# Kernel optimization log

Hardware: AMD Instinct MI355X
Metric: run time of the kernel (lower is better)

Reference implementation:

```python
"""Hybrid interleaved decoder trunk: 4 layers, layer i uses token mixer (i mod 3).

Mixers: 0 = HGRN2 gated linear recurrence with state expansion (chunkwise),
        1 = mLSTM matrix memory with exponential input gate and max stabiliser (chunkwise-parallel),
        2 = sliding-window (128) grouped-query attention with ALiBi, QK-norm and learned sinks (banded blocks).
Each layer (macaron):
  h = x + 1/2 * SwiGLU_1(RMSNorm(x))
  h = h + Mixer_{i mod 3}(RMSNorm(h))
  h = h + 1/2 * SwiGLU_2(RMSNorm(h))
  x = h + sigmoid(RMSNorm(h) W_gate) * (p[i] W_ple)
Inputs: x (BATCH, SEQ, D_MODEL), p (DEPTH, BATCH, SEQ, 256), stacked weights.
Output: (BATCH, SEQ, D_MODEL).
"""
import jax, jax.numpy as jnp
from jax import lax

D_MODEL = 1024
BATCH = 1
SEQ = 16384
DEPTH = 4

N_MIXERS = 3
PLE_DIM = 256
D_FF = 2816
EPS = 1e-6
HG_HEADS = 8
HG_DK = D_MODEL // HG_HEADS
HG_DV = D_MODEL // HG_HEADS
HG_CHUNK = 64
ML_HEADS = 4
ML_DQK = D_MODEL // 2 // ML_HEADS
ML_DV = D_MODEL // ML_HEADS
ML_CHUNK = 64
ML_GATE_CAP = 15.0
SW_HEADS = 16
SW_KV_HEADS = 4
SW_GROUP = SW_HEADS // SW_KV_HEADS
SW_HD = 64
WINDOW = 128
SW_BLOCK = 128
N_A = (DEPTH + 2) // 3
N_B = (DEPTH + 1) // 3
N_C = DEPTH // 3


def rmsnorm(x, gain):
    xf = x.astype(jnp.float32)
    y = xf * lax.rsqrt(jnp.mean(xf * xf, axis=-1, keepdims=True) + EPS)
    return (y * gain.astype(jnp.float32)).astype(x.dtype)


def swiglu(x, w_gu, w_down):
    g, u = jnp.split(x @ w_gu, 2, axis=-1)
    return (jax.nn.silu(g) * u) @ w_down


def to_chunks(t, L):
    B, T, H, d = t.shape
    return t.reshape(B, T // L, L, H, d).transpose(1, 0, 3, 2, 4)


def from_chunks(t):
    N, B, H, L, d = t.shape
    return t.transpose(1, 0, 3, 2, 4).reshape(B, N * L, H, d)


def gate_chunks(t, L):
    B, T, H = t.shape
    return t.reshape(B, T // L, L, H).transpose(1, 0, 3, 2)


def alibi_slopes(n_heads):
    return jnp.asarray([2.0 ** (-8.0 * (h + 1) / n_heads) for h in range(n_heads)], jnp.float32)


def hgrn2_mixer(x, lb, w_in, g_norm, w_out):
    """x (B,T,D) normalised; lb (D,) lower bound of the forget gate."""
    B, T, _ = x.shape
    q, f, i, og = jnp.split(x @ w_in, 4, axis=-1)
    q = jax.nn.silu(q).astype(jnp.float32)
    f = f.astype(jnp.float32)
    lb = lb.astype(jnp.float32)
    log_f = jnp.logaddexp(jnp.log(lb), jnp.log1p(-lb) + jax.nn.log_sigmoid(f))
    k = (1.0 - lb) * jax.nn.sigmoid(-f)
    L = HG_CHUNK
    qc = to_chunks(q.reshape(B, T, HG_HEADS, HG_DK), L)
    kc = to_chunks(k.reshape(B, T, HG_HEADS, HG_DK), L)
    gc = to_chunks(log_f.reshape(B, T, HG_HEADS, HG_DK), L)
    vc = to_chunks(i.astype(jnp.float32).reshape(B, T, HG_HEADS, HG_DV), L)
    causal = jnp.tril(jnp.ones((L, L), bool))

    def step(S, inp):
        q_, k_, v_, g_ = inp
        b = jnp.cumsum(g_, axis=2)
        o_inter = jnp.einsum('bhtk,bhkv->bhtv', q_ * jnp.exp(b), S)
        diff = b[:, :, :, None, :] - b[:, :, None, :, :]
        decay = jnp.exp(jnp.where(causal[:, :, None], diff, -jnp.inf))
        A = jnp.einsum('bhtk,bhsk,bhtsk->bhts', q_, k_, decay)
        o_intra = jnp.einsum('bhts,bhsv->bhtv', A, v_)
        b_last = b[:, :, -1:, :]
        S_new = jnp.exp(b_last[:, :, 0, :])[..., None] * S + jnp.einsum(
            'bhsk,bhsv->bhkv', k_ * jnp.exp(b_last - b), v_)
        return S_new, o_inter + o_intra

    S0 = jnp.zeros((B, HG_HEADS, HG_DK, HG_DV), jnp.float32)
    _, o = lax.scan(step, S0, (qc, kc, vc, gc))
    o = rmsnorm(from_chunks(o), g_norm)
    o = o.reshape(B, T, D_MODEL).astype(x.dtype) * jax.nn.silu(og)
    return o @ w_out


def mlstm_mixer(x, w_qkvo, w_if, b_if, norm_g, w_out):
    B, T, _ = x.shape
    dqk_all = ML_HEADS * ML_DQK
    q, k, v, og = jnp.split(x @ w_qkvo, [dqk_all, 2 * dqk_all, 2 * dqk_all + D_MODEL], axis=-1)
    gates = (x @ w_if).astype(jnp.float32) + b_if.astype(jnp.float32)
    gates = ML_GATE_CAP * jnp.tanh(gates / ML_GATE_CAP)
    ig, fg = jnp.split(gates, 2, axis=-1)
    lf = jax.nn.log_sigmoid(fg)
    L = ML_CHUNK
    qc = to_chunks(q.astype(jnp.float32).reshape(B, T, ML_HEADS, ML_DQK), L)
    kc = to_chunks(k.astype(jnp.float32).reshape(B, T, ML_HEADS, ML_DQK), L) * (ML_DQK ** -0.5)
    vc = to_chunks(v.astype(jnp.float32).reshape(B, T, ML_HEADS, ML_DV), L)
    ic = gate_chunks(ig, L)
    fc = gate_chunks(lf, L)
    causal = jnp.tril(jnp.ones((L, L), bool))

    def step(carry, inp):
        C, n, m = carry
        q_, k_, v_, i_, f_ = inp
        b = jnp.cumsum(f_, axis=-1)
        log_intra = jnp.where(causal, b[..., :, None] - b[..., None, :] + i_[..., None, :], -jnp.inf)
        log_inter = b + m[..., None]
        m_t = jnp.maximum(jnp.max(log_intra, axis=-1), log_inter)
        w_intra = jnp.exp(log_intra - m_t[..., None])
        w_inter = jnp.exp(log_inter - m_t)
        scores = jnp.einsum('bhtk,bhsk->bhts', q_, k_) * w_intra
        num = w_inter[..., None] * jnp.einsum('bhtk,bhkv->bhtv', q_, C) + jnp.einsum('bhts,bhsv->bhtv', scores, v_)
        den = w_inter * jnp.einsum('bhtk,bhk->bht', q_, n) + jnp.sum(scores, axis=-1)
        h = num / jnp.maximum(jnp.abs(den), jnp.exp(-m_t))[..., None]
        b_L = b[..., -1]
        log_state = b_L + m
        log_src = b_L[..., None] - b + i_
        m_new = jnp.maximum(log_state, jnp.max(log_src, axis=-1))
        w_src = jnp.exp(log_src - m_new[..., None])
        decay = jnp.exp(log_state - m_new)
        C_new = decay[..., None, None] * C + jnp.einsum('bhsk,bhsv->bhkv', k_ * w_src[..., None], v_)
        n_new = decay[..., None] * n + jnp.einsum('bhs,bhsk->bhk', w_src, k_)
        return (C_new, n_new, m_new), h

    carry0 = (jnp.zeros((B, ML_HEADS, ML_DQK, ML_DV), jnp.float32),
              jnp.zeros((B, ML_HEADS, ML_DQK), jnp.float32),
              jnp.zeros((B, ML_HEADS), jnp.float32))
    _, h = lax.scan(step, carry0, (qc, kc, vc, ic, fc))
    h = rmsnorm(from_chunks(h), norm_g.reshape(ML_HEADS, ML_DV))
    h = h.reshape(B, T, D_MODEL).astype(x.dtype) * jax.nn.sigmoid(og)
    return h @ w_out


def swa_mixer(x, w_qkv, q_gain, k_gain, sinks, w_o):
    B, T, _ = x.shape
    nq = SW_HEADS * SW_HD
    nk = SW_KV_HEADS * SW_HD
    q, k, v = jnp.split(x @ w_qkv, [nq, nq + nk], axis=-1)
    q = rmsnorm(q.reshape(B, T, SW_HEADS, SW_HD), q_gain)
    k = rmsnorm(k.reshape(B, T, SW_KV_HEADS, SW_HD), k_gain)
    v = v.reshape(B, T, SW_KV_HEADS, SW_HD)
    nb = T // SW_BLOCK
    qb = q.reshape(B, nb, SW_BLOCK, SW_KV_HEADS, SW_GROUP, SW_HD)

    def band(t):
        tb = t.reshape(B, nb, SW_BLOCK, SW_KV_HEADS, SW_HD)
        prev = jnp.pad(tb, ((0, 0), (1, 0), (0, 0), (0, 0), (0, 0)))[:, :-1]
        return jnp.concatenate([prev, tb], axis=2)

    kk, vv = band(k), band(v)
    s = jnp.einsum('bnqkgd,bnskd->bnkgqs', qb, kk).astype(jnp.float32) * (SW_HD ** -0.5)
    qpos = jnp.arange(SW_BLOCK)
    kpos = jnp.arange(2 * SW_BLOCK) - SW_BLOCK
    dist = (qpos[:, None] - kpos[None, :]).astype(jnp.float32)
    blk_start = jnp.arange(nb) * SW_BLOCK
    valid = (dist >= 0) & (dist < WINDOW) & ((blk_start[:, None, None] + kpos[None, None, :]) >= 0)
    slopes = alibi_slopes(SW_HEADS).reshape(SW_KV_HEADS, SW_GROUP)
    s = s - slopes[:, :, None, None] * dist
    s = jnp.where(valid[None, :, None, None], s, -jnp.inf)
    sink = jnp.broadcast_to(sinks.astype(jnp.float32).reshape(SW_KV_HEADS, SW_GROUP)[:, :, None, None],
                            s.shape[:-1] + (1,))
    probs = jax.nn.softmax(jnp.concatenate([s, sink], axis=-1), axis=-1)[..., :-1]
    o = jnp.einsum('bnkgqs,bnskd->bnqkgd', probs.astype(vv.dtype), vv).reshape(B, T, nq)
    return o @ w_o


def setup_inputs(seed: int = 0) -> dict:
    key = jax.random.key(seed)
    ks = jax.random.split(key, 24)
    f32 = jnp.float32

    def nrm(k, shape, fan_in):
        return jax.random.normal(k, shape, f32) * (fan_in ** -0.5)

    D = D_MODEL
    b_if = jnp.concatenate([
        0.1 * jax.random.normal(ks[11], (N_B, ML_HEADS), f32),
        jnp.linspace(3.0, 6.0, ML_HEADS, dtype=f32)[None, :] + 0.1 * jax.random.normal(ks[12], (N_B, ML_HEADS), f32),
    ], axis=-1)
    return {
        "x": jax.random.normal(ks[0], (BATCH, SEQ, D), f32),
        "p": jax.random.normal(ks[1], (DEPTH, BATCH, SEQ, PLE_DIM), f32),
        "norm_gains": 1.0 + 0.02 * jax.random.normal(ks[2], (DEPTH, 4, D), f32),
        "w_ffn_gu": nrm(ks[3], (DEPTH, 2, D, 2 * D_FF), D),
        "w_ffn_down": nrm(ks[4], (DEPTH, 2, D_FF, D), D_FF),
        "w_ple_gate": nrm(ks[5], (DEPTH, D, D), D),
        "w_ple_proj": nrm(ks[6], (DEPTH, PLE_DIM, D), PLE_DIM),
        "hg_lower_bounds": 0.5 * jax.random.normal(ks[7], (DEPTH, D), f32),
        "hg_w_in": nrm(ks[8], (N_A, D, 4 * D), D),
        "hg_g_norm": 1.0 + 0.02 * jax.random.normal(ks[9], (N_A, HG_DV), f32),
        "hg_w_out": nrm(ks[10], (N_A, D, D), D),
        "ml_w_qkvo": nrm(ks[13], (N_B, D, 2 * ML_HEADS * ML_DQK + 2 * D), D),
        "ml_w_if": nrm(ks[14], (N_B, D, 2 * ML_HEADS), D),
        "ml_b_if": b_if,
        "ml_norm": 1.0 + 0.02 * jax.random.normal(ks[15], (N_B, D), f32),
        "ml_w_out": nrm(ks[16], (N_B, D, D), D),
        "sw_w_qkv": nrm(ks[17], (N_C, D, (SW_HEADS + 2 * SW_KV_HEADS) * SW_HD), D),
        "sw_q_norm": 1.0 + 0.02 * jax.random.normal(ks[18], (N_C, SW_HD), f32),
        "sw_k_norm": 1.0 + 0.02 * jax.random.normal(ks[19], (N_C, SW_HD), f32),
        "sw_sinks": 0.5 * jax.random.normal(ks[20], (N_C, SW_HEADS), f32),
        "sw_w_o": nrm(ks[21], (N_C, SW_HEADS * SW_HD, D), SW_HEADS * SW_HD),
    }


def reference(x, p, norm_gains, w_ffn_gu, w_ffn_down, w_ple_gate, w_ple_proj,
              hg_lower_bounds, hg_w_in, hg_g_norm, hg_w_out,
              ml_w_qkvo, ml_w_if, ml_b_if, ml_norm, ml_w_out,
              sw_w_qkv, sw_q_norm, sw_k_norm, sw_sinks, sw_w_o):
    lbs = jnp.cumsum(jax.nn.softmax(hg_lower_bounds.astype(jnp.float32), axis=0), axis=0)
    lbs = lbs - lbs[0:1]
    for layer in range(DEPTH):
        g = norm_gains[layer]
        h = x + 0.5 * swiglu(rmsnorm(x, g[0]), w_ffn_gu[layer, 0], w_ffn_down[layer, 0])
        xn = rmsnorm(h, g[1])
        kind = layer % N_MIXERS
        j = layer // N_MIXERS
        if kind == 0:
            mix = hgrn2_mixer(xn, lbs[layer], hg_w_in[j], hg_g_norm[j], hg_w_out[j])
        elif kind == 1:
            mix = mlstm_mixer(xn, ml_w_qkvo[j], ml_w_if[j], ml_b_if[j], ml_norm[j], ml_w_out[j])
        else:
            mix = swa_mixer(xn, sw_w_qkv[j], sw_q_norm[j], sw_k_norm[j], sw_sinks[j], sw_w_o[j])
        h = h + mix
        h = h + 0.5 * swiglu(rmsnorm(h, g[2]), w_ffn_gu[layer, 1], w_ffn_down[layer, 1])
        gate = jax.nn.sigmoid(rmsnorm(h, g[3]) @ w_ple_gate[layer])
        x = h + gate * (p[layer] @ w_ple_proj[layer])
    return x
```

## Files before the change

### kernel.hip

```cpp
#include <hip/hip_runtime.h>
#include <hip/hip_cooperative_groups.h>
#include <cstdio>
#include <cstdint>
namespace cg = cooperative_groups;
namespace pg8 {
#define PG8_LAS __attribute__((address_space(3)))
typedef unsigned short bf16_t;
typedef short bf16x8 __attribute__((ext_vector_type(8)));
typedef float f32x4 __attribute__((ext_vector_type(4)));
typedef unsigned u32x4 __attribute__((ext_vector_type(4)));
constexpr int BM = 256, BK = 64, HALF = 128, HTB = HALF * BK * 2  , STAGE_BYTES = 8 * HTB, NXCD = 8, WGM = 2;

__host__ __device__ __forceinline__ int lds_byte(int r, int c) { const int st = (r >> 4) * 2 + (c >> 5), rr = r & 15, cc = c & 31, ob = rr * 64 + cc * 2; return st * 1024 + (ob ^ (((ob >> 9) & 1) << 5)); }
__host__ __device__ __forceinline__ void stage_rc(int b, int& R, int& C) { const int st = b / 1024, sb = b % 1024, swz = sb ^ (((sb >> 9) & 1) << 5); R = (st >> 1) * 16 + swz / 64; C = (st & 1) * 32 + (swz % 64) / 2; }
__host__ __device__ __forceinline__ int perm32(int rho) { const int n = rho >> 4, i = rho & 15; return 8 * (i >> 2) + 4 * n + (i & 3); }

struct Unit { int pm, pn; };
struct Gemm { const bf16_t* A; const bf16_t* Bt; int M, N, K; };

struct StaticOrder {
    int nM, nN, nwg, G, c;
    __host__ __device__ void init(int M, int N, int G_, int c_) { nM = M / BM; nN = N / BM; nwg = nM * nN; G = G_; c = c_; }
    __host__ __device__ bool next(int i, Unit& u) const {
        const long L = (long)i * G + c; if (L >= nwg) return false;
        int wgid = (int)L; { const int q = nwg / NXCD, r = nwg % NXCD, xcd = wgid % NXCD, off = wgid / NXCD; wgid = (xcd < r ? xcd * (q + 1) : r * (q + 1) + (xcd - r) * q) + off; }
        const int nig = WGM * nN, gid = wgid / nig, fm = gid * WGM, gsz = (nM - fm) < WGM ? (nM - fm) : WGM;
        u.pm = fm + ((wgid % nig) % gsz); u.pn = (wgid % nig) / gsz; return true;
    }
    __device__ __forceinline__ void a_ready(const Unit&) const {}
    __device__ __forceinline__ void done(const Unit&) const {}
};

__device__ __forceinline__ unsigned cvt_pk_bf16(float lo, float hi) { unsigned r; asm volatile("v_cvt_pk_bf16_f32 %0, %1, %2" : "=v"(r) : "v"(lo), "v"(hi)); return r; }
typedef float f32x2 __attribute__((ext_vector_type(2)));
template <class Epi, class Sched, bool ALIGN_EPI = false, bool SP2 = false>
__device__ __forceinline__ void gemm_phase(PG8_LAS unsigned char* lds, const Gemm g, const Sched& S, const Epi& E) {
    int tid_l = threadIdx.x; asm volatile("" : "+v"(tid_l));
    const int tid = tid_l, wid = __builtin_amdgcn_readfirstlane(tid >> 6), lane = tid & 63, wr = wid >> 2, wc = wid & 3, fr = lane & 15, fq = lane >> 4;
    const int K = g.K, nt = K / BK;
    unsigned voffA[2], voffB[2];
#pragma unroll
    for (int i = 0; i < 2; ++i) { int R, C; stage_rc(tid * 16 + i * 8192, R, C); const int Rb = Epi::PERM ? ((R & ~31) + perm32(R & 31)) : R;
        voffA[i] = (unsigned)(R * K + C) * 2u; voffB[i] = (unsigned)(Rb * K + C) * 2u; }
    const size_t kstep = (size_t)(BK * 2);
    const size_t hstep = (size_t)HALF * K * 2;
    const size_t tstep = 2 * hstep;
    const unsigned ldsw = (unsigned)wid * 1024u;
    const int aoff = lds_byte(wr * 64 + fr, fq * 8), boff = lds_byte(wc * 32 + fr, fq * 8);
#define PG8_SA(b, h) (((b) * 2 + (h)) * HTB)
#define PG8_SB(b, h) ((4 + (b) * 2 + (h)) * HTB)
#define PG8_STAGE(bufoff, gbase, voff) do { _Pragma("unroll") for (int _i = 0; _i < 2; ++_i) \
        __builtin_amdgcn_global_load_lds((const unsigned*)((const char*)(gbase) + (voff)[_i]), (PG8_LAS unsigned*)(lds + (bufoff) + ldsw + _i * 8192), 16, 0, 0); } while (0)
#define PG8_LDA(dst, b, h) do { _Pragma("unroll") for (int m = 0; m < 4; ++m) _Pragma("unroll") for (int k = 0; k < 2; ++k) dst[m][k] = *(const PG8_LAS bf16x8*)(lds + PG8_SA(b, h) + aoff + m * 2048 + k * 1024); } while (0)
#define PG8_LDB(dst, b, h) do { _Pragma("unroll") for (int n = 0; n < 2; ++n) _Pragma("unroll") for (int k = 0; k < 2; ++k) dst[n][k] = *(const PG8_LAS bf16x8*)(lds + PG8_SB(b, h) + boff + n * 2048 + k * 1024); } while (0)
#define PG8_MMA(ai, bj, At, Bt) do { __builtin_amdgcn_s_setprio(1); _Pragma("unroll") for (int m = 0; m < 4; ++m) _Pragma("unroll") for (int n = 0; n < 2; ++n) _Pragma("unroll") for (int k = 0; k < 2; ++k) \
        acc[ai][bj][m][n] = __builtin_amdgcn_mfma_f32_16x16x32_bf16(Bt[n][k], At[m][k], acc[ai][bj][m][n], 0, 0, 0); __builtin_amdgcn_s_setprio(0); } while (0)
#define PG8_WAIT_V(n) asm volatile("s_waitcnt vmcnt(" #n ")" ::: "memory")
#define PG8_WAIT_L(n) asm volatile("s_waitcnt lgkmcnt(" #n ")" ::: "memory")
#define PG8_BAR __builtin_amdgcn_s_barrier()
#define PG8_SCHED __builtin_amdgcn_sched_barrier(0)
    Unit cur, nxt; int ui = 0; float epre[8];
    if (!S.next(0, cur)) return;
    f32x4 acc[2][2][4][2];
#pragma unroll
// ... 141 lines not shown
struct XcdBarrier {
    unsigned* bar; unsigned x;
    volatile LAS unsigned* st;
};

__device__ __forceinline__ XcdBarrier xcd_barrier_post(unsigned* bar, volatile LAS unsigned* st) {
    XcdBarrier b; b.bar = bar; b.x = xb_xcc_id(); b.st = st;
    if (threadIdx.x == 0) (void)xb_add(&bar[XB_XCNT(b.x)], 1u);
    return b;
}
__device__ __forceinline__ void xcd_barrier_complete(unsigned* bar, unsigned x, unsigned& nloc, unsigned& nx) {
    const unsigned G = gridDim.x * gridDim.y * gridDim.z;
    unsigned sum, cnt, mine, sp = 0u;
    for (;;) {
        sum = 0u; cnt = 0u; mine = 0u;
#pragma unroll
        for (unsigned j = 0; j < 16; ++j) { const unsigned c = xb_ld(&bar[XB_XCNT(j)]); sum += c; cnt += (c > 0u) ? 1u : 0u; mine = (j == x) ? c : mine; }
        if (sum == G) break;
        __builtin_amdgcn_s_sleep(1);
        if ((++sp & 255u) == 0u) { if (xb_ld(&bar[XB_TMO])) break; if (sp > XB_SPIN_CAP) { atomicAdd(&bar[XB_TMO], 1u); break; } }
    }
    nloc = mine > 0u ? mine : 1u; nx = cnt > 0u ? cnt : 1u;
}

__device__ __forceinline__ void xcd_barrier(const XcdBarrier& b) {
    asm volatile("s_waitcnt vmcnt(0)" ::: "memory");
    __syncthreads();
    if (threadIdx.x == 0) {
        unsigned* bar = b.bar;
        __builtin_amdgcn_s_waitcnt(0);
        unsigned nloc = b.st[0], nx = b.st[1];
        if (nloc == 0u) { xcd_barrier_complete(bar, b.x, nloc, nx); b.st[0] = nloc; b.st[1] = nx; }
        const unsigned old = xb_add(&bar[XB_XSUB(b.x)], 1u);
        const unsigned gen = old / nloc;
        if (old + 1u == (gen + 1u) * nloc) {
            __builtin_amdgcn_fence(__ATOMIC_RELEASE, "agent");
            asm volatile("s_waitcnt vmcnt(0)" ::: "memory");
            const unsigned og = xb_add(&bar[XB_TOP], 1u);
            const unsigned tg = og / nx;
            if (og + 1u == (tg + 1u) * nx) xb_add(&bar[XB_TOPGEN], 1u);
            else XB_SPIN(xb_ld(&bar[XB_TOPGEN]) == tg, bar);
            __builtin_amdgcn_fence(__ATOMIC_ACQUIRE, "agent");
            xb_add(&bar[XB_XGEN(b.x)], 1u);
            asm volatile("s_waitcnt vmcnt(0)" ::: "memory");
        } else {
            XB_SPIN(xb_ld(&bar[XB_XGEN(b.x)]) == gen, bar);
            __builtin_amdgcn_fence(__ATOMIC_ACQUIRE, "agent");
            asm volatile("s_waitcnt vmcnt(0)" ::: "memory");
        }
    }
    __syncthreads();
}

namespace pg8 {
__device__ __forceinline__ float row_rs(const ss_t* ss, int row) { return ss ? __builtin_amdgcn_rsqf((float)ss[row] * SS_INV + 1e-6f) : 1.0f; }

struct EpiRsBf16 {
    static constexpr bool PERM = true, AFTER_DRAIN = false;
    bf16_t* O; int ldc; const ss_t* ss;
    __device__ __forceinline__ void prefetch(const Unit&, int, int, float (&)[8]) const {}
    __device__ __forceinline__ void operator()(const f32x4 (&acc)[2][2][4][2], const Unit& u, int wr, int wc, int fr, int fq, const float (&pre)[8]) const {
        const int row0 = u.pm * BM + wr * 64 + fr, col0 = u.pn * BM + wc * 32 + 8 * fq;
#pragma unroll
        for (int ai = 0; ai < 2; ++ai)
#pragma unroll
            for (int m = 0; m < 4; ++m) { const int row = row0 + ai * HALF + m * 16; const float sc = row_rs(ss, row); bf16_t* rowp = O + (size_t)row * ldc + col0;
#pragma unroll
                for (int bj = 0; bj < 2; ++bj) { const f32x4 v0 = acc[ai][bj][m][0] * sc, v1 = acc[ai][bj][m][1] * sc;
                    u32x4 w; w.x = cvt_pk_bf16(v0[0], v0[1]); w.y = cvt_pk_bf16(v0[2], v0[3]); w.z = cvt_pk_bf16(v1[0], v1[1]); w.w = cvt_pk_bf16(v1[2], v1[3]);
                    *(u32x4*)(rowp + bj * HALF) = w; } }
    }
};
struct EpiSwiGLU {
    static constexpr bool PERM = true, AFTER_DRAIN = false;
    bf16_t* O; int ldc; const ss_t* ss;
    __device__ __forceinline__ void prefetch(const Unit& u, int wr, int fr, float (&pre)[8]) const {
        const int row0 = u.pm * BM + wr * 64 + fr;
#pragma unroll
        for (int ai = 0; ai < 2; ++ai)
#pragma unroll
            for (int m = 0; m < 4; ++m) pre[ai * 4 + m] = row_rs(ss, row0 + ai * HALF + m * 16);
    }
    __device__ __forceinline__ void operator()(const f32x4 (&acc)[2][2][4][2], const Unit& u, int wr, int wc, int fr, int fq, const float (&pre)[8]) const {
        const int row0 = u.pm * BM + wr * 64 + fr, col0 = u.pn * HALF + wc * 32 + 8 * fq;
#pragma unroll
        for (int ai = 0; ai < 2; ++ai)
#pragma unroll
            for (int m = 0; m < 4; ++m) { const int row = row0 + ai * HALF + m * 16; const float sc = pre[ai * 4 + m];
                float r[8];
#pragma unroll
                for (int n = 0; n < 2; ++n)
#pragma unroll
                    for (int i = 0; i < 4; ++i) { const float g = acc[ai][0][m][n][i] * sc, uu = acc[ai][1][m][n][i] * sc;
                        r[n * 4 + i] = g * __builtin_amdgcn_rcpf(1.0f + __builtin_amdgcn_exp2f(-1.4426950408889634f * g)) * uu; }
                u32x4 w; w.x = cvt_pk_bf16(r[0], r[1]); w.y = cvt_pk_bf16(r[2], r[3]); w.z = cvt_pk_bf16(r[4], r[5]); w.w = cvt_pk_bf16(r[6], r[7]);
                *(u32x4*)(O + (size_t)row * ldc + col0) = w; }
    }
};
template <bool PLE_MODE> struct EpiResid {
    static constexpr bool PERM = true, AFTER_DRAIN = false;
    const bf16_t* base; bf16_t* xb; float* out; ss_t* ss_out; float alpha; const ss_t* ss_in; const bf16_t* pp;
    __device__ __forceinline__ void prefetch(const Unit&, int, int, float (&)[8]) const {}
    __device__ __forceinline__ void operator()(const f32x4 (&acc)[2][2][4][2], const Unit& u, int wr, int wc, int fr, int fq, const float (&pre)[8]) const {
        const int row0 = u.pm * BM + wr * 64 + fr, col0 = u.pn * BM + wc * 32 + 8 * fq;
#pragma unroll
        for (int ai = 0; ai < 2; ++ai)
// ... 235 lines not shown
                  QA[t * 136 + k] = (bf16)(pk2(qa, 0.f) & 0xffffu);
                  KA[t * 136 + k] = (bf16)(pk2(ka, 0.f) & 0xffffu);
                  QB[t * 136 + k] = (bf16)(pk2(qa * ebm, 0.f) & 0xffffu);
                  o[i] = ka * etm; }
              u32x4 w0, w1; w0.x = pk2(o[0], o[1]); w0.y = pk2(o[2], o[3]); w0.z = pk2(o[4], o[5]); w0.w = pk2(o[6], o[7]);
              w1.x = pk2(o[8], o[9]); w1.y = pk2(o[10], o[11]); w1.z = pk2(o[12], o[13]); w1.w = pk2(o[14], o[15]);
              LAS u32x4* d = (LAS u32x4*)(KUt + k * 72 + 16 * qtr); d[0] = w0; d[1] = w1; }
            LDS_BAR();
            const int tb = w >> 2, vt = w & 3;
            u32x2 ogw[4];
            { const bf16* ogp = proj + (size_t)(t0 + 32 * tb + tl) * 4096 + 3072 + hd * 128 + 32 * vt + 4 * hh;
#pragma unroll
              for (int g = 0; g < 4; ++g) ogw[g] = *(const u32x2*)(ogp + 8 * g); }
            f32x16 acc; ZERO16(acc);
#pragma unroll
            for (int sb = 0; sb < 2; ++sb) { if (sb <= tb) { f32x16 P; ZERO16(P);
                mm32<8>(P, KA + (32 * sb) * 136, 136, QA + (32 * tb) * 136, 136, lane);
                if (sb == tb) {
#pragma unroll
                    for (int r = 0; r < 16; ++r) if (crow(r, hh) > tl) P[r] = 0.f; }
                const LAS bf16* vrow = Vt + (32 * vt + tl) * 72 + 32 * sb;
                mm_accop(acc, vrow, P, 0, hh); mm_accop(acc, vrow, P, 1, hh); } }
            mm32<8>(acc, Sb + (32 * vt) * 136, 136, QB + (32 * tb) * 136, 136, lane);
            float ssq = 0.f;
#pragma unroll
            for (int r = 0; r < 16; ++r) ssq += acc[r] * acc[r];
            ssq += __shfl_xor(ssq, 32);
            if (lane < 32) red[vt * 64 + 32 * tb + lane] = ssq;
            { const int ka = 32 * skt0 + tl, kb = ka + 32;
              const float da = __expf((totl[ka] + totl[128 + ka]) + (totl[256 + ka] + totl[384 + ka])), db = __expf((totl[kb] + totl[128 + kb]) + (totl[256 + kb] + totl[384 + kb]));
#pragma unroll
              for (int r = 0; r < 16; ++r) { S0[r] *= da; S1[r] *= db; }
              mm32<4>(S0, Vt + (32 * svt) * 72, 72, KUt + (32 * skt0) * 72, 72, lane);
              mm32<4>(S1, Vt + (32 * svt) * 72, 72, KUt + (32 * skt0 + 32) * 72, 72, lane); }
            LDS_BAR();
            { const int t = 32 * tb + tl; const float tot = (red[t] + red[64 + t]) + (red[128 + t] + red[192 + t]); const float rms = __builtin_amdgcn_rsqf(tot * (1.0f / 128.0f) + EPS);
              bf16* op = mixo + (size_t)(t0 + t) * 1024 + hd * 128;
#pragma unroll
              for (int g = 0; g < 4; ++g) { const int v0 = 32 * vt + 8 * g + 4 * hh; const u32x2 ow = ogw[g]; const f32x4 gn = *(const f32x4*)(gnorm + v0);
                  const float o0 = acc[4 * g + 0] * rms * gn[0] * siluf_(bflo(ow.x)), o1 = acc[4 * g + 1] * rms * gn[1] * siluf_(bfhi(ow.x));
                  const float o2 = acc[4 * g + 2] * rms * gn[2] * siluf_(bflo(ow.y)), o3 = acc[4 * g + 3] * rms * gn[3] * siluf_(bfhi(ow.y));
                  u32x2 o; o.x = pk2(o0, o1); o.y = pk2(o2, o3); *(u32x2*)(op + v0) = o; } }
            LDS_BAR();
        }
    }
}

constexpr float ML_SCALE = 0.08838834764831845f;
__device__ __forceinline__ void ml_gates(LAS unsigned char* lds, const bf16* xb, const ss_t* ss, const float* wif, const float* bif, float* gates, int tid, int G) {
    LAS float* wl = (LAS float*)lds;
    const int lane = tid & 63, w = tid >> 6;
    for (int i = tid; i < 8192; i += NTHR) wl[i] = wif[i];
    __syncthreads();
    for (int row0 = (blockIdx.x * 8 + w) * 4; row0 < T; row0 += G * 32) { float a[4][8]; unsigned xr[4][16];
#pragma unroll
        for (int r = 0; r < 4; ++r) { const bf16* xp = xb + (size_t)(row0 + r) * 1024 + lane;
#pragma unroll
            for (int i = 0; i < 16; ++i) xr[r][i] = xp[64 * i]; }
#pragma unroll
        for (int r = 0; r < 4; ++r)
#pragma unroll
            for (int j = 0; j < 8; ++j) a[r][j] = 0.f;
#pragma unroll
        for (int i = 0; i < 16; ++i) { const int kx = lane + 64 * i; const f32x4 w0 = *(const LAS f32x4*)(wl + kx * 8), w1 = *(const LAS f32x4*)(wl + kx * 8 + 4);
#pragma unroll
            for (int r = 0; r < 4; ++r) { const float xv = bf2f(xr[r][i]);
                a[r][0] += xv * w0[0]; a[r][1] += xv * w0[1]; a[r][2] += xv * w0[2]; a[r][3] += xv * w0[3]; a[r][4] += xv * w1[0]; a[r][5] += xv * w1[1]; a[r][6] += xv * w1[2]; a[r][7] += xv * w1[3]; } }
#pragma unroll
        for (int r = 0; r < 4; ++r)
#pragma unroll
            for (int j = 0; j < 8; ++j) {
#pragma unroll
                for (int o = 1; o < 64; o <<= 1) a[r][j] += __shfl_xor(a[r][j], o); }
        if (lane < 4) { const int row = row0 + lane; const float rs = 1.0f / sqrtf((float)ss[row] * SS_INV + EPS); float o[8];
#pragma unroll
            for (int j = 0; j < 8; ++j) { float g = (lane == 0 ? a[0][j] : lane == 1 ? a[1][j] : lane == 2 ? a[2][j] : a[3][j]) * rs + bif[j]; g = 15.0f * tanhf(g * (1.0f / 15.0f)); o[j] = (j < 4) ? g : -log1pf(expf(-g)); }
            f32x4* gp = (f32x4*)(gates + (size_t)row * 8); gp[0] = (f32x4){o[0], o[1], o[2], o[3]}; gp[1] = (f32x4){o[4], o[5], o[6], o[7]}; }
    }
    __syncthreads();
}
__device__ __forceinline__ void ml_phaseA(LAS unsigned char* lds, const bf16* proj, const float* gates, float* state, float* dec, float* nst, int tid, int G) {
    LAS bf16* KUt = (LAS bf16*)lds;
    LAS bf16* Vt = (LAS bf16*)(lds + 18432);
    LAS float* wsrc = (LAS float*)(lds + 55296);
    LAS float* lfv = (LAS float*)(lds + 55552);
    LAS float* bcs = (LAS float*)(lds + 55808);
    const int lane = tid & 63, w = tid >> 6, k = tid & 127, qtr = tid >> 7, tl = lane & 31;
    for (int item = blockIdx.x; item < 256; item += G) {
        const int sc = item >> 2, hd = item & 3;
        f32x16 S0, S1, S2, S3; ZERO16(S0); ZERO16(S1); ZERO16(S2); ZERO16(S3); float nrun = 0.f, btot = 0.f;
        unsigned kr[16]; u32x4 vr[4]; float lfn = 0.f, ign = 0.f;
#define MLA_LOAD(T0) do { const bf16* kp_ = proj + (size_t)((T0) + 16 * qtr) * 3072 + 512 + hd * 128 + k; _Pragma("unroll") for (int i = 0; i < 16; ++i) kr[i] = kp_[(size_t)i * 3072]; \
            const u32x4* vp_ = (const u32x4*)(proj + (size_t)((T0) + (tid & 63)) * 3072 + 1024 + hd * 256 + 32 * (tid >> 6)); vr[0] = vp_[0]; vr[1] = vp_[1]; vr[2] = vp_[2]; vr[3] = vp_[3]; \
            if (tid < 64) { lfn = gates[(size_t)((T0) + tid) * 8 + 4 + hd]; ign = gates[(size_t)((T0) + tid) * 8 + hd]; } } while (0)
        MLA_LOAD(sc * 256);
#pragma unroll 1
        for (int jc = 0; jc < 4; ++jc) { const int t0 = (sc * 4 + jc) * 64;
            const float ig = ign;
            if (tid < 64) lfv[tid] = lfn;
            { LAS bf16* vd = Vt + (32 * (tid >> 6)) * 72 + (tid & 63); stage_vt8(vr[0], vd, 72); stage_vt8(vr[1], vd + 8 * 72, 72); stage_vt8(vr[2], vd + 16 * 72, 72); stage_vt8(vr[3], vd + 24 * 72, 72); }
            unsigned kc[16];
#pragma unroll
            for (int i = 0; i < 16; ++i) kc[i] = kr[i];
            if (jc < 3) MLA_LOAD(t0 + 64);
            LDS_BAR();
            if (tid < 64) { float b = 0.f, bc = 0.f;
                for (int s = 0; s < 64; ++s) { const float v = lfv[s]; bc += v; if (s <= tid) b += v; }
// ... 152 lines not shown
        LDS_BAR();
#pragma unroll 1
        for (int rep = 0; rep < 2; ++rep) { const int task = w + 8 * rep, g = task >> 2, qb = task & 3, hq = kvh * 4 + g, tq = 32 * qb + tl;
            const float slope = exp2f(-0.5f * (float)(hq + 1)), sink = sinks[hq];
            const int dbase = tl - 4 * hh; const unsigned dmax = (nb == 0) ? (unsigned)(tq + 1) : 128u;
            const LAS bf16* qrow = Qs + (g * 128 + 32 * qb) * 72; const LAS bf16* krow = Ks + (32 * qb) * 72;
            float m = sink;
#pragma unroll 1
            for (int kb = 0; kb < 5; ++kb) { f32x16 S; ZERO16(S); mm32<4>(S, krow + (32 * kb) * 72, 72, qrow, 72, lane);
                const int db = dbase + 128 - 32 * kb;
#pragma unroll
                for (int r = 0; r < 16; ++r) { const int dist = db - ((r & 3) + 8 * (r >> 2)); const float sc = S[r] * 0.125f - slope * (float)dist; if ((unsigned)dist < dmax) m = fmaxf(m, sc); } }
            m = fmaxf(m, __shfl_xor(m, 32));
            float l = 0.f; f32x16 O0, O1; ZERO16(O0); ZERO16(O1);
#pragma unroll 1
            for (int kb = 0; kb < 5; ++kb) { f32x16 S; ZERO16(S); mm32<4>(S, krow + (32 * kb) * 72, 72, qrow, 72, lane);
                const int db = dbase + 128 - 32 * kb;
#pragma unroll
                for (int r = 0; r < 16; ++r) { const int dist = db - ((r & 3) + 8 * (r >> 2)); const float sc = S[r] * 0.125f - slope * (float)dist; const float p = ((unsigned)dist < dmax) ? __expf(sc - m) : 0.f; S[r] = p; l += p; }
                const LAS bf16* vr0 = Vt + tl * 264 + 32 * qb + 32 * kb; const LAS bf16* vr1 = vr0 + 32 * 264;
                mm_accop(O0, vr0, S, 0, hh); mm_accop(O0, vr0, S, 1, hh); mm_accop(O1, vr1, S, 0, hh); mm_accop(O1, vr1, S, 1, hh); }
            l += __shfl_xor(l, 32); l += __expf(sink - m);
            const float inv = 1.0f / l; bf16* op = mixo + (size_t)(128 * nb + tq) * 1024 + hq * 64;
#pragma unroll
            for (int gq = 0; gq < 4; ++gq) { const int d0 = 8 * gq + 4 * hh; u32x2 o;
                o.x = pk2(O0[4 * gq] * inv, O0[4 * gq + 1] * inv); o.y = pk2(O0[4 * gq + 2] * inv, O0[4 * gq + 3] * inv); *(u32x2*)(op + d0) = o;
                o.x = pk2(O1[4 * gq] * inv, O1[4 * gq + 1] * inv); o.y = pk2(O1[4 * gq + 2] * inv, O1[4 * gq + 3] * inv); *(u32x2*)(op + 32 + d0) = o; } }
        LDS_BAR();
    }
}

#ifndef REP_GU
#define REP_GU 1
#endif
#ifndef REP_PRO
#define REP_PRO 1
#endif
#ifndef REP_SYNC
#define REP_SYNC 1
#endif
#ifndef REP_MIX
#define REP_MIX 1
#endif
#ifndef MK_PER_PHASE_LAUNCH
#define MK_PER_PHASE_LAUNCH 0
#endif
__global__ void __launch_bounds__(NTHR, 2) fwd(Args a) {
    extern __shared__ __attribute__((aligned(16))) unsigned char lds_raw[];
    LAS unsigned char* lds = (LAS unsigned char*)lds_raw;
    const int G0 = gridDim.x;
    if (threadIdx.x < 16) ((LAS unsigned*)(lds + LDS_BARST))[threadIdx.x] = 0u;
    __syncthreads();
    const XcdBarrier bar = xcd_barrier_post((unsigned*)(a.ws + WS_BAR), (volatile LAS unsigned*)(lds + LDS_BARST));
    const int ph_hi = a.ph_hi;
    if (a.ph_lo == 0) {
#ifndef DIS_PRO
#pragma unroll 1
        for (int rr = 0; rr < REP_PRO; ++rr) prologue(a, lds, (int)threadIdx.x, G0);
#endif
        if (1 < ph_hi) { xcd_barrier(bar); } }
    if (ph_hi < 0) cg::this_grid().sync();
    unsigned char* const ws0 = a.ws; float* const out0 = a.out;
    for (int p = (a.ph_lo > 1 ? a.ph_lo : 1); p < ph_hi; ++p) {
        int tid = threadIdx.x; asm volatile("" : "+v"(tid));
        int G = G0; asm volatile("" : "+s"(G));
        int bid = blockIdx.x; asm volatile("" : "+s"(bid));
        size_t zoff = 0; asm volatile("" : "+s"(zoff));
        unsigned char* ws = ws0 + zoff; float* OUT = out0 + zoff;
        ss_t* SS = (ss_t*)(ws + WS_SS);
        bf16* ACT = (bf16*)(ws + WS_ACT); bf16* PROJ = (bf16*)(ws + WS_PROJ); bf16* MIXO = (bf16*)(ws + WS_MIXO); bf16* PPb = (bf16*)(ws + WS_PP);
        float* STATE = (float*)(ws + WS_STATE); float* DEC = (float*)(ws + WS_DEC); float* NST = (float*)(ws + WS_NST); float* GATES = (float*)(ws + WS_GATES);
        const float* PAR = (const float*)(ws + WS_PAR);
        int layer = 0, step = 0;
        { const int q = p - 1;
            if (q < 10) { layer = 0; step = q; } else if (q < 20) { layer = 1; step = q - 10; }
            else if (q < 28) { layer = 2; step = q - 20; if (step >= 3) step = (step == 3) ? 10 : step + 2; } else { layer = 3; step = q - 28; } }
        const int kind = layer % 3, j = layer / 3;
        bf16* xb_in = (bf16*)(ws + ((layer & 1) ? WS_XB1 : WS_XB0)); bf16* xb_out = (bf16*)(ws + ((layer & 1) ? WS_XB0 : WS_XB1));
        if (step == 0 || step == 7) { const int sub = (step == 7) ? 1 : 0;
            pg8::Gemm g{xb_in, (const bf16*)(ws + WS_WGU) + (size_t)(layer * 2 + sub) * 2 * FF * D, T, 2 * FF, D}; pg8::StaticOrder S; S.init(T, 2 * FF, G, bid);
            pg8::EpiSwiGLU E{ACT, FF, SS + (size_t)(layer * 4 + sub * 2) * T};

#ifndef DIS_GU
#pragma unroll 1
 for (int rr = 0; rr < REP_GU; ++rr) pg8::gemm_phase<pg8::EpiSwiGLU, pg8::StaticOrder, true, true>(lds, g, S, E);
#endif
            if (step == 0 && G == 256 && bid >= 128) {
                pg8::Gemm g2{(const bf16*)(ws + WS_PB) + (size_t)layer * T * PLE_DIM, (const bf16*)(ws + WS_WPP) + (size_t)layer * D * PLE_DIM, T, D, PLE_DIM}; pg8::EpiRsBf16 E2{PPb, D, nullptr};
                pg8::StaticOrder S2; S2.init(T, D, 128, bid - 128);
                pg8::gemm_phase<pg8::EpiRsBf16, pg8::StaticOrder, true, true>(lds, g2, S2, E2); }
 }
        else if (step == 1 || step == 8 || step == 6) {
            pg8::Gemm g; pg8::EpiResid<false> E; E.out = nullptr; E.xb = xb_in; E.ss_in = nullptr; E.pp = nullptr; E.base = xb_in;
            if (step == 6) { const bf16* wo = (kind == 0) ? (const bf16*)(ws + WS_HGOUT) + (size_t)j * D * D : (kind == 1) ? (const bf16*)(ws + WS_MLOUT) : (const bf16*)(ws + WS_SWOUT);
                g = pg8::Gemm{MIXO, wo, T, D, D}; E.alpha = 1.0f; E.ss_out = SS + (size_t)(layer * 4 + 2) * T; }
            else { const int sub = (step == 8) ? 1 : 0; g = pg8::Gemm{ACT, (const bf16*)(ws + WS_WDN) + (size_t)(layer * 2 + sub) * D * FF, T, D, FF}; E.alpha = 0.5f;
                E.ss_out = SS + (size_t)(layer * 4 + 1 + 2 * sub) * T; }
            pg8::StaticOrder S; S.init(T, D, G, bid);

#ifndef DIS_RES
 pg8::gemm_phase<pg8::EpiResid<false>, pg8::StaticOrder, true, true>(lds, g, S, E);
#endif
 }
        else if (step == 2) {
#pragma unroll 1
            for (int rep = 0; rep < (G == 256 ? 1 : 2); ++rep) { pg8::Gemm g; pg8::EpiRsBf16 E;
                if (rep == 0) { const int N = (kind == 0) ? 4 * D : (kind == 1) ? 3 * D : 1536;
                    const bf16* wi = (kind == 0) ? (const bf16*)(ws + WS_HGIN) + (size_t)j * 4 * D * D : (kind == 1) ? (const bf16*)(ws + WS_MLIN) : (const bf16*)(ws + WS_SWIN);
                    g = pg8::Gemm{xb_in, wi, T, N, D}; E = pg8::EpiRsBf16{PROJ, N, SS + (size_t)(layer * 4 + 1) * T}; }
                else { g = pg8::Gemm{(const bf16*)(ws + WS_PB) + (size_t)layer * T * PLE_DIM, (const bf16*)(ws + WS_WPP) + (size_t)layer * D * PLE_DIM, T, D, PLE_DIM}; E = pg8::EpiRsBf16{PPb, D, nullptr}; }
                pg8::StaticOrder S; S.init(T, g.N, G, bid);

#ifndef DIS_RS
 pg8::gemm_phase<pg8::EpiRsBf16, pg8::StaticOrder, true, true>(lds, g, S, E);
#endif
 }

#ifndef DIS_GATES
 if (kind == 1) ml_gates(lds, xb_in, SS + (size_t)(layer * 4 + 1) * T, (const float*)(ws + WS_WIF), PAR + 256, GATES, tid, G);
#endif
 }
        else if (step == 3) {
#ifndef DIS_A
#pragma unroll 1
 for (int rr = 0; rr < REP_MIX; ++rr)
 if (kind == 0) hg_phaseA(lds, PROJ, (const float*)(ws + WS_LB) + j * D, STATE, DEC, tid, G); else ml_phaseA(lds, PROJ, GATES, STATE, DEC, NST, tid, G);
#endif
 }
        else if (step == 4) {
#ifndef DIS_SCAN
 scan_phase(STATE, DEC, kind == 1 ? 1 : 0, NST, kind == 1 ? 64 : 32, tid, G);
#endif
 }
        else if (step == 5) {
#ifndef DIS_HGC
#pragma unroll 1
 for (int rr = 0; rr < REP_MIX; ++rr)
 if (kind == 0) hg_phaseC(lds, PROJ, (const float*)(ws + WS_LB) + j * D, STATE, PAR + j * 128, MIXO, tid, G);
#endif
#ifndef DIS_MLC
#pragma unroll 1
 for (int rr = 0; rr < REP_MIX; ++rr)
 if (kind == 1) ml_phaseC(lds, PROJ, GATES, STATE, NST, PAR + 512, MIXO, tid, G);
#endif
 }
        else if (step == 10) {
#ifndef DIS_SWA
#pragma unroll 1
 for (int rr = 0; rr < REP_MIX; ++rr)
 swa_phase(lds, PROJ, PAR + 1536, PAR + 1600, PAR + 1664, MIXO, tid, G);
#endif
 }
        else if (step == 9) {
            pg8::Gemm g{xb_in, (const bf16*)(ws + WS_WPG) + (size_t)layer * D * D, T, D, D}; pg8::StaticOrder S; S.init(T, D, G, bid);
            pg8::EpiResid<true> E; E.base = xb_in; E.out = (layer == 3) ? OUT : nullptr; E.xb = xb_out; E.ss_out = SS + (size_t)((layer + 1) * 4) * T; E.alpha = 1.0f; E.ss_in = SS + (size_t)(layer * 4 + 3) * T; E.pp = PPb;

#ifndef DIS_PLE
 pg8::gemm_phase<pg8::EpiResid<true>, pg8::StaticOrder, true, true>(lds, g, S, E);
#endif
 }
        if (p + 1 < ph_hi) {
#pragma unroll 1
            for (int rr = 0; rr < REP_SYNC; ++rr) xcd_barrier(bar); }
    }
}

extern "C" void kernel_launch(void* const* d_in, const int* in_sizes, int n_in, void* d_out, int out_size, void* d_ws, size_t ws_size, hipStream_t stream) {
    static int grid = 0;
    if (grid == 0) {
        if (n_in != 21 || in_sizes[0] != T * D || out_size != T * D || ws_size < WS_END) { fprintf(stderr, "kernel_launch: unexpected problem (n_in %d, in0 %d, out %d, ws %zu; need ws >= %zu)\n", n_in, n_in > 0 ? in_sizes[0] : -1, out_size, ws_size, (size_t)WS_END); grid = -1; return; }
        int dev = 0, cus = 0, per_cu = 0;
        if (hipGetDevice(&dev) != hipSuccess || hipDeviceGetAttribute(&cus, hipDeviceAttributeMultiprocessorCount, dev) != hipSuccess) { fprintf(stderr, "kernel_launch: device query failed\n"); grid = -1; return; }
        if (hipFuncSetAttribute((const void*)fwd, hipFuncAttributeMaxDynamicSharedMemorySize, LDS_BYTES) != hipSuccess) { fprintf(stderr, "kernel_launch: hipFuncSetAttribute failed\n"); grid = -1; return; }
        if (hipOccupancyMaxActiveBlocksPerMultiprocessor(&per_cu, (const void*)fwd, NTHR, LDS_BYTES) != hipSuccess || per_cu < 1) { fprintf(stderr, "kernel_launch: occupancy query gave %d\n", per_cu); per_cu = 1; }
        (void)hipGetLastError();
        grid = cus;
    }
    if (grid < 0) return;
    (void)hipMemsetAsync((char*)d_ws + WS_BAR, 0, 16384, stream);
    Args a{};
    for (int i = 0; i < 21; ++i) a.in[i] = (const float*)d_in[i];
    a.out = (float*)d_out; a.ws = (unsigned char*)d_ws;
#if MK_PER_PHASE_LAUNCH
    for (int p = 0; p < NPHASE; ++p) { a.ph_lo = p; a.ph_hi = p + 1; hipLaunchKernelGGL(fwd, dim3(grid), dim3(NTHR), LDS_BYTES, stream, a); }
#else
    a.ph_lo = 0; a.ph_hi = NPHASE;
    void* args[] = {&a};
    const hipError_t e = hipLaunchCooperativeKernel((const void*)fwd, dim3(grid), dim3(NTHR), args, LDS_BYTES, stream);
    if (e != hipSuccess) fprintf(stderr, "kernel_launch: cooperative launch failed: %s (grid %d)\n", hipGetErrorString(e), grid);
#endif
}
```

Measured before the change: 3.613 ms.

## Use XCD-local barriers between phases whose data stays within one XCD

Records each block's XCD id, checks at startup that blocks map round-robin onto 8 distinct XCDs, and then swaps the full grid barrier for a per-XCD barrier after several phases. The mLSTM gate pass now gives each XCD a contiguous slab of rows so its output stays local, and the GEMM group width WGM is raised from 2 to 4. The aim is to avoid global barrier cost and cross-XCD traffic. Correctness depends on every phase picked for the local barrier only consuming data produced on the same XCD, which the tile ordering must guarantee.

After: 3.497 ms (median of 3 runs). 3.2% less time.

```diff
diff --git a/kernel.hip b/kernel.hip
--- a/kernel.hip
+++ b/kernel.hip
@@ -9,7 +9,7 @@
 typedef short bf16x8 __attribute__((ext_vector_type(8)));
 typedef float f32x4 __attribute__((ext_vector_type(4)));
 typedef unsigned u32x4 __attribute__((ext_vector_type(4)));
-constexpr int BM = 256, BK = 64, HALF = 128, HTB = HALF * BK * 2  , STAGE_BYTES = 8 * HTB, NXCD = 8, WGM = 2;
+constexpr int BM = 256, BK = 64, HALF = 128, HTB = HALF * BK * 2  , STAGE_BYTES = 8 * HTB, NXCD = 8, WGM = 4;
 
 __host__ __device__ __forceinline__ int lds_byte(int r, int c) { const int st = (r >> 4) * 2 + (c >> 5), rr = r & 15, cc = c & 31, ob = rr * 64 + cc * 2; return st * 1024 + (ob ^ (((ob >> 9) & 1) << 5)); }
 __host__ __device__ __forceinline__ void stage_rc(int b, int& R, int& C) { const int st = b / 1024, sb = b % 1024, swz = sb ^ (((sb >> 9) & 1) << 5); R = (st >> 1) * 16 + swz / 64; C = (st & 1) * 32 + (swz % 64) / 2; }
@@ -257,6 +257,24 @@
     __syncthreads();
 }
 
+__device__ __forceinline__ void xcd_barrier_local(const XcdBarrier& b) {
+    asm volatile("s_waitcnt vmcnt(0)" ::: "memory");
+    __syncthreads();
+    if (threadIdx.x == 0) {
+        unsigned* bar = b.bar;
+        __builtin_amdgcn_s_waitcnt(0);
+        unsigned nloc = b.st[0]; if (nloc == 0u) nloc = 1u;
+        const unsigned old = xb_add(&bar[XB_XSUB(b.x)], 1u);
+        const unsigned gen = old / nloc;
+        if (old + 1u == (gen + 1u) * nloc) xb_add(&bar[XB_XGEN(b.x)], 1u);
+        else XB_SPIN(xb_ld(&bar[XB_XGEN(b.x)]) == gen, bar);
+        __builtin_amdgcn_fence(__ATOMIC_ACQUIRE, "agent");
+        asm volatile("s_waitcnt vmcnt(0)" ::: "memory");
+    }
+    __syncthreads();
+}
+#define XB_MAP 3584
+
 namespace pg8 {
 __device__ __forceinline__ float row_rs(const ss_t* ss, int row) { return ss ? __builtin_amdgcn_rsqf((float)ss[row] * SS_INV + 1e-6f) : 1.0f; }
 
@@ -598,7 +616,9 @@
     const int lane = tid & 63, w = tid >> 6;
     for (int i = tid; i < 8192; i += NTHR) wl[i] = wif[i];
     __syncthreads();
-    for (int row0 = (blockIdx.x * 8 + w) * 4; row0 < T; row0 += G * 32) { float a[4][8]; unsigned xr[4][16];
+    const int rbase = (G == 256) ? (2048 * ((int)blockIdx.x & 7) + 64 * ((int)blockIdx.x >> 3) + 4 * w) : ((int)blockIdx.x * 8 + w) * 4;
+    const int rstep = (G == 256) ? 32 : G * 32, rend = (G == 256) ? (rbase + 64) : T;
+    for (int row0 = rbase; row0 < rend; row0 += rstep) { float a[4][8]; unsigned xr[4][16];
 #pragma unroll
         for (int r = 0; r < 4; ++r) { const bf16* xp = xb + (size_t)(row0 + r) * 1024 + lane;
 #pragma unroll
@@ -857,6 +877,7 @@
     if (threadIdx.x < 16) ((LAS unsigned*)(lds + LDS_BARST))[threadIdx.x] = 0u;
     __syncthreads();
     const XcdBarrier bar = xcd_barrier_post((unsigned*)(a.ws + WS_BAR), (volatile LAS unsigned*)(lds + LDS_BARST));
+    if (threadIdx.x == 0) ((unsigned*)(a.ws + WS_BAR))[XB_MAP + blockIdx.x] = bar.x;
     const int ph_hi = a.ph_hi;
     if (a.ph_lo == 0) {
 #ifndef DIS_PRO
@@ -865,6 +886,14 @@
 #endif
         if (1 < ph_hi) { xcd_barrier(bar); } }
     if (ph_hi < 0) cg::this_grid().sync();
+    int local_ok = 0;
+    if (a.ph_lo == 0 && G0 == 256) {
+        if (threadIdx.x == 0) { unsigned* xm = (unsigned*)(a.ws + WS_BAR) + XB_MAP; unsigned ok = 1u, seen = 0u;
+            for (int b = 0; b < 8; ++b) { const unsigned x = xb_ld(xm + b); if (x > 15u || ((seen >> x) & 1u)) ok = 0u; seen |= 1u << (x & 15u); }
+            for (int b = 8; b < 256; ++b) { if (xb_ld(xm + b) != xb_ld(xm + (b & 7))) ok = 0u; }
+            ((volatile LAS unsigned*)(lds + LDS_BARST))[4] = ok; }
+        __syncthreads();
+        local_ok = (int)__builtin_amdgcn_readfirstlane(((volatile LAS unsigned*)(lds + LDS_BARST))[4]); }
     unsigned char* const ws0 = a.ws; float* const out0 = a.out;
     for (int p = (a.ph_lo > 1 ? a.ph_lo : 1); p < ph_hi; ++p) {
         int tid = threadIdx.x; asm volatile("" : "+v"(tid));
@@ -966,7 +995,7 @@
  }
         if (p + 1 < ph_hi) {
 #pragma unroll 1
-            for (int rr = 0; rr < REP_SYNC; ++rr) xcd_barrier(bar); }
+            for (int rr = 0; rr < REP_SYNC; ++rr) { if (local_ok && (step == 0 || step == 1 || step == 6 || step == 7 || step == 8 || step == 9)) xcd_barrier_local(bar); else xcd_barrier(bar); } }
     }
 }
 
```
